# Kernel tuning notes

Hardware: AMD Instinct MI355X
Metric: run time of the kernel (lower is better)

Reference implementation:

```python
import jax
import jax.numpy as jnp
from jax import lax

D_MODEL = 2048
BATCH = 4
SEQ = 4096
DEPTH = 4

N_MIXERS = 4
DEEPNORM_ALPHA = (2.0 * DEPTH) ** 0.25
DEEPNORM_BETA = (8.0 * DEPTH) ** -0.25
LN_EPS = 1e-5
D_FF = 4 * D_MODEL
NEG_INF = -1e30

LRU_WIDTH = D_MODEL
LRU_BLOCKS = 8
LRU_BLOCK_W = LRU_WIDTH // LRU_BLOCKS
CONV_WIDTH = 4
LRU_C = 8.0

ATTN_HEAD_DIM = 128
ATTN_HEADS = D_MODEL // ATTN_HEAD_DIM
MOBA_BLOCK = 256
MOBA_TOPK = 3
MOBA_Q_CHUNK = 16
ROPE_THETA = 500000.0
ROPE_DIM = ATTN_HEAD_DIM // 4

RWKV_HEAD_DIM = 64
RWKV_HEADS = D_MODEL // RWKV_HEAD_DIM
RWKV_DECAY_LORA = 96
RWKV_AAA_LORA = 96
RWKV_GATE_LORA = 256
RWKV_LNX_EPS = 64e-5

POOL_WINDOWS = (2, 4, 8, 16)
POOL_GROUPS = len(POOL_WINDOWS)
POOL_GROUP_W = D_MODEL // POOL_GROUPS


def _layers_of(mixer):
    return len(range(mixer, DEPTH, N_MIXERS))


def _layer_norm(x, g, b):
    x32 = x.astype(jnp.float32)
    mean = jnp.mean(x32, axis=-1, keepdims=True)
    var = jnp.mean(jnp.square(x32 - mean), axis=-1, keepdims=True)
    return ((x32 - mean) * lax.rsqrt(var + LN_EPS) * g + b).astype(x.dtype)


def _sqrelu_mlp(x, w1, w2):
    h = jax.nn.relu(x @ w1)
    return (h * h) @ w2


def _linear_recurrence_combine(left, right):
    a_l, b_l = left
    a_r, b_r = right
    return a_l * a_r, a_r * b_l + b_r


def _rglru_mixer(x, w_in, conv_w, conv_b, gate_a_w, gate_a_b, gate_x_w, gate_x_b, lam, w_out):
    bsz, seqlen, _ = x.shape
    gate, u = jnp.split(x @ w_in, 2, axis=-1)
    u = lax.conv_general_dilated(
        u, conv_w[:, None, :], window_strides=(1,), padding=[(CONV_WIDTH - 1, 0)],
        dimension_numbers=("NWC", "WIO", "NWC"), feature_group_count=LRU_WIDTH) + conv_b
    ub = u.reshape(bsz, seqlen, LRU_BLOCKS, LRU_BLOCK_W)
    r = jax.nn.sigmoid((jnp.einsum("bsnw,nwv->bsnv", ub, gate_a_w) + gate_a_b).astype(jnp.float32))
    i = jax.nn.sigmoid((jnp.einsum("bsnw,nwv->bsnv", ub, gate_x_w) + gate_x_b).astype(jnp.float32))
    log_a = -LRU_C * r * jax.nn.softplus(-lam.astype(jnp.float32)).reshape(LRU_BLOCKS, LRU_BLOCK_W)
    a = jnp.exp(log_a)
    b = ub.astype(jnp.float32) * i * jnp.sqrt(-jnp.expm1(2.0 * log_a))
    _, h = lax.associative_scan(_linear_recurrence_combine, (a, b), axis=1)
    h = h.reshape(bsz, seqlen, LRU_WIDTH).astype(x.dtype)
    return (jax.nn.gelu(gate) * h) @ w_out


def _partial_rope(t, cos, sin):
    half = ROPE_DIM // 2
    t32 = t.astype(jnp.float32)
    t1, t2 = t32[..., :half], t32[..., half:ROPE_DIM]
    c, s = cos[None, :, None, :], sin[None, :, None, :]
    return jnp.concatenate([t1 * c - t2 * s, t2 * c + t1 * s, t32[..., ROPE_DIM:]], axis=-1).astype(t.dtype)


def _moba_mixer(x, w_qkv, w_out):
    bsz, seqlen, _ = x.shape
    n_blk = -(-seqlen // MOBA_BLOCK)
    pad = n_blk * MOBA_BLOCK - seqlen
    top_k = min(MOBA_TOPK, n_blk)
    qkv = (x @ w_qkv).reshape(bsz, seqlen, 3, ATTN_HEADS, ATTN_HEAD_DIM)
    q, k, v = qkv[:, :, 0], qkv[:, :, 1], qkv[:, :, 2]
    pos = jnp.arange(seqlen, dtype=jnp.float32)
    inv_freq = ROPE_THETA ** (-jnp.arange(0, ROPE_DIM, 2, dtype=jnp.float32) / ROPE_DIM)
    ang = pos[:, None] * inv_freq[None, :]
    cos, sin = jnp.cos(ang), jnp.sin(ang)
    q = (_partial_rope(q, cos, sin) * (ATTN_HEAD_DIM ** -0.5)).transpose(0, 2, 1, 3)
    k = _partial_rope(k, cos, sin).transpose(0, 2, 1, 3)
    v = v.transpose(0, 2, 1, 3)
    blk_shape = (bsz, ATTN_HEADS, n_blk, MOBA_BLOCK, ATTN_HEAD_DIM)
    k_blk = jnp.pad(k, ((0, 0), (0, 0), (0, pad), (0, 0))).reshape(blk_shape)
    v_blk = jnp.pad(v, ((0, 0), (0, 0), (0, pad), (0, 0))).reshape(blk_shape)
    k_mean = jnp.mean(k_blk.astype(jnp.float32), axis=3)
    gate = jnp.einsum("bhsd,bhnd->bhsn", q.astype(jnp.float32), k_mean)
    q_blk = jnp.arange(seqlen) // MOBA_BLOCK
    past = jnp.arange(n_blk)[None, :] < q_blk[:, None]
    gate = jnp.where(past, gate, NEG_INF)
    _, sel = lax.top_k(gate, top_k)
    sel_valid = sel < q_blk[:, None]
    b_idx = jnp.arange(bsz)[:, None, None, None]
    h_idx = jnp.arange(ATTN_HEADS)[None, :, None, None]
    key_off = jnp.arange(MOBA_BLOCK)
    n_sel = top_k * MOBA_BLOCK

    def chunk(c):
        start = c * MOBA_Q_CHUNK
        q_c = lax.dynamic_slice_in_dim(q, start, MOBA_Q_CHUNK, axis=2)
        sel_c = lax.dynamic_slice_in_dim(sel, start, MOBA_Q_CHUNK, axis=2)
        valid_c = lax.dynamic_slice_in_dim(sel_valid, start, MOBA_Q_CHUNK, axis=2)
        own = start // MOBA_BLOCK
        k_own = lax.dynamic_index_in_dim(k_blk, own, axis=2, keepdims=False)
        v_own = lax.dynamic_index_in_dim(v_blk, own, axis=2, keepdims=False)
        k_sel = k_blk[b_idx, h_idx, sel_c]
        v_sel = v_blk[b_idx, h_idx, sel_c]
        s_sel = jnp.einsum("bhcd,bhcjpd->bhcjp", q_c, k_sel, preferred_element_type=jnp.float32)
        s_sel = jnp.where(valid_c[..., None], s_sel, NEG_INF)
        s_own = jnp.einsum("bhcd,bhpd->bhcp", q_c, k_own, preferred_element_type=jnp.float32)
        q_pos = start + jnp.arange(MOBA_Q_CHUNK)
        k_pos = own * MOBA_BLOCK + key_off
        s_own = jnp.where(k_pos[None, :] <= q_pos[:, None], s_own, NEG_INF)
        s = jnp.concatenate([s_sel.reshape(bsz, ATTN_HEADS, MOBA_Q_CHUNK, n_sel), s_own], axis=-1)
        p = jax.nn.softmax(s, axis=-1).astype(v.dtype)
        p_sel = p[..., :n_sel].reshape(bsz, ATTN_HEADS, MOBA_Q_CHUNK, top_k, MOBA_BLOCK)
        p_own = p[..., n_sel:]
        return (jnp.einsum("bhcjp,bhcjpd->bhcd", p_sel, v_sel)
                + jnp.einsum("bhcp,bhpd->bhcd", p_own, v_own))

    o = lax.map(chunk, jnp.arange(seqlen // MOBA_Q_CHUNK))
    o = o.transpose(1, 0, 3, 2, 4).reshape(bsz, seqlen, ATTN_HEADS * ATTN_HEAD_DIM)
    return o @ w_out


def _token_shift(x):
    return jnp.pad(x, ((0, 0), (1, 0), (0, 0)))[:, :-1]


def _rwkv7_step(state, inp):
    r_t, w_t, k_t, v_t, kk_t, b_t = inp
    sa = jnp.einsum("bhvk,bhk->bhv", state, -kk_t)
    state = (state * w_t[:, :, None, :]
             + jnp.einsum("bhv,bhk->bhvk", sa, b_t)
             + jnp.einsum("bhv,bhk->bhvk", v_t, k_t))
    return state, jnp.einsum("bhvk,bhk->bhv", state, r_t)


def _rwkv7_mixer(x, mu, w_rkv, w0, w_w1, w_w2, a0, a_w1, a_w2, g_w1, g_w2,
                 k_k, k_a, r_k, lnx_g, lnx_b, w_out):
    f32 = jnp.float32
    bsz, seqlen, _ = x.shape
    hs = (bsz, seqlen, RWKV_HEADS, RWKV_HEAD_DIM)
    xx = _token_shift(x) - x
    x_rkv = x[:, :, None, :] + xx[:, :, None, :] * mu[:3]
    rkv = jnp.einsum("bsgd,gde->bsge", x_rkv, w_rkv)
    r, k, v = rkv[:, :, 0], rkv[:, :, 1], rkv[:, :, 2]
    xw = x + xx * mu[3]
    xa = x + xx * mu[4]
    xg = x + xx * mu[5]
    w_log = -jax.nn.softplus(-(w0 + jnp.tanh(xw @ w_w1) @ w_w2).astype(f32)) - 0.5
    decay = jnp.exp(-jnp.exp(w_log)).reshape(hs)
    a = jax.nn.sigmoid((a0 + (xa @ a_w1) @ a_w2).astype(f32))
    g = jax.nn.sigmoid(xg @ g_w1) @ g_w2
    kk = (k * k_k).astype(f32).reshape(hs)
    kk = kk / jnp.maximum(jnp.sqrt(jnp.sum(kk * kk, axis=-1, keepdims=True)), 1e-12)
    k32 = (k.astype(f32) * (1.0 + (a - 1.0) * k_a)).reshape(hs)
    r32 = r.astype(f32).reshape(hs)
    v32 = v.astype(f32).reshape(hs)
    b = kk * a.reshape(hs)
    xs = tuple(jnp.moveaxis(t, 1, 0) for t in (r32, decay, k32, v32, kk, b))
    state0 = jnp.zeros((bsz, RWKV_HEADS, RWKV_HEAD_DIM, RWKV_HEAD_DIM), f32)
    _, y = lax.scan(_rwkv7_step, state0, xs)
    y = jnp.moveaxis(y, 0, 1)
    mean = jnp.mean(y, axis=-1, keepdims=True)
    var = jnp.mean(jnp.square(y - mean), axis=-1, keepdims=True)
    y = ((y - mean) * lax.rsqrt(var + RWKV_LNX_EPS)).reshape(bsz, seqlen, D_MODEL) * lnx_g + lnx_b
    bonus = jnp.sum(r32 * k32 * r_k, axis=-1, keepdims=True) * v32
    y = y + bonus.reshape(bsz, seqlen, D_MODEL)
    return (y.astype(x.dtype) * g) @ w_out


def _pool_mixer(x, w_pool, pool_scale):
    bsz, seqlen, _ = x.shape
    x32 = x.astype(jnp.float32)
    csum = jnp.pad(jnp.cumsum(x32, axis=1), ((0, 0), (1, 0), (0, 0)))
    t = jnp.arange(seqlen)
    groups = []
    for gi, w in enumerate(POOL_WINDOWS):
        sl = slice(gi * POOL_GROUP_W, (gi + 1) * POOL_GROUP_W)
        upper = csum[:, 1:, sl]
        lower = jnp.pad(csum[:, :seqlen - w + 1, sl], ((0, 0), (w - 1, 0), (0, 0)))
        count = jnp.minimum(t + 1, w).astype(jnp.float32)[None, :, None]
        groups.append((upper - lower) / count - x32[:, :, sl])
    pooled = jnp.stack(groups, axis=2).astype(x.dtype)
    y = jnp.einsum("bsgc,gce->bsge", pooled, w_pool).reshape(bsz, seqlen, D_MODEL)
    return y * pool_scale


def setup_inputs(seed: int = 0) -> dict:
    key = jax.random.key(seed)
    keys = list(jax.random.split(key, 48))
    f32 = jnp.float32

    def nrm(shape, scale):
        return jax.random.normal(keys.pop(), shape, f32) * scale

    def uni(shape, lo, hi):
        return jax.random.uniform(keys.pop(), shape, f32, lo, hi)

    n_a, n_b, n_c, n_d = (_layers_of(m) for m in range(N_MIXERS))
    D, R = D_MODEL, LRU_WIDTH
    beta = DEEPNORM_BETA
    u = uni((n_a, R), 0.9, 0.999)
    a_base = u ** (1.0 / LRU_C)
    return {
        "x": nrm((BATCH, SEQ, D), 1.0),
        "ln_g": 1.0 + nrm((DEPTH, 2, D), 0.05),
        "ln_b": nrm((DEPTH, 2, D), 0.01),
        "mlp_w1": nrm((DEPTH, D, D_FF), D ** -0.5),
        "mlp_w2": nrm((DEPTH, D_FF, D), D_FF ** -0.5 * beta),
        "rg_w_in": nrm((n_a, D, 2 * R), D ** -0.5),
        "rg_conv_w": nrm((n_a, CONV_WIDTH, R), CONV_WIDTH ** -0.5),
        "rg_conv_b": nrm((n_a, R), 0.01),
        "rg_gate_a_w": nrm((n_a, LRU_BLOCKS, LRU_BLOCK_W, LRU_BLOCK_W), LRU_BLOCK_W ** -0.5),
        "rg_gate_a_b": nrm((n_a, LRU_BLOCKS, LRU_BLOCK_W), 0.01),
        "rg_gate_x_w": nrm((n_a, LRU_BLOCKS, LRU_BLOCK_W, LRU_BLOCK_W), LRU_BLOCK_W ** -0.5),
# ... rest of the reference not shown
```

## Files before the change

### kernel.hip

```cpp
#include <hip/hip_runtime.h>
#include <hip/hip_cooperative_groups.h>
#include <cstdio>
namespace cg = cooperative_groups;

#define LAS __attribute__((address_space(3)))
typedef unsigned short bf16_t;
typedef short bf16x8 __attribute__((ext_vector_type(8)));
typedef float f32x4 __attribute__((ext_vector_type(4)));
typedef float f32x2 __attribute__((ext_vector_type(2)));
typedef unsigned u32x4 __attribute__((ext_vector_type(4)));
typedef unsigned u32x2 __attribute__((ext_vector_type(2)));
typedef __bf16 bfv2 __attribute__((ext_vector_type(2)));
#define DI __device__ __forceinline__

constexpr int T = 16384, D = 2048, SEQ = 4096, DFF = 8192;
constexpr float ALPHA = 1.6817928305074290f;
constexpr float LN_EPS = 1e-5f;

constexpr size_t SZ_DD = (size_t)D * D * 2;
constexpr size_t O_W1T = 0;
constexpr size_t O_W2T = O_W1T + 4 * (size_t)DFF * D * 2;
constexpr size_t O_WIN = O_W2T + 4 * (size_t)DFF * D * 2;
constexpr size_t O_GATES = O_WIN + (size_t)4096 * D * 2;
constexpr size_t O_RGOUT = O_GATES + (size_t)8 * 512 * 256 * 2;
// ... 350 lines not shown
DI void rg_conv_phase(int tid_, int bid_, const bf16_t* gu, bf16_t* uc, const float* cw, const float* cb) {
    const size_t n8 = (size_t)T * D / 8;
    const size_t stride = (size_t)gridDim.x * 512;
    constexpr int U = 4;
    for (size_t ib = (size_t)bid_ * 512 + tid_; ib < n8; ib += stride * U) {
        u32x4 uu[U][4];
#pragma unroll
        for (int u = 0; u < U; ++u) {
            const size_t i = ib + u * stride;
            const int t = (int)(i >> 8), c = (int)(i & 255) * 8, s = t & (SEQ - 1);
#pragma unroll
            for (int j = 0; j < 4; ++j)
                uu[u][j] = (i < n8 && s - 3 + j >= 0) ? *(const u32x4*)(gu + (size_t)(t - 3 + j) * 4096 + 2048 + c) : (u32x4){0u, 0u, 0u, 0u};
        }
#pragma unroll
        for (int u = 0; u < U; ++u) {
            const size_t i = ib + u * stride;
            if (i >= n8) break;
            const int c = (int)(i & 255) * 8;
            float a[8];
            { const f32x4 b0 = *(const f32x4*)(cb + c), b1 = *(const f32x4*)(cb + c + 4);
#pragma unroll
              for (int e = 0; e < 4; ++e) { a[e] = b0[e]; a[4 + e] = b1[e]; } }
#pragma unroll
            for (int j = 0; j < 4; ++j) {
                const u32x4 q = uu[u][j];
                const f32x4 w0 = *(const f32x4*)(cw + j * D + c), w1 = *(const f32x4*)(cw + j * D + c + 4);
                a[0] += w0[0] * bflo(q[0]); a[1] += w0[1] * bfhi(q[0]); a[2] += w0[2] * bflo(q[1]); a[3] += w0[3] * bfhi(q[1]);
                a[4] += w1[0] * bflo(q[2]); a[5] += w1[1] * bfhi(q[2]); a[6] += w1[2] * bflo(q[3]); a[7] += w1[3] * bfhi(q[3]);
            }
            u32x4 o = {pk_bf16(a[0], a[1]), pk_bf16(a[2], a[3]), pk_bf16(a[4], a[5]), pk_bf16(a[6], a[7])};
            *(u32x4*)(uc + i * 8) = o;
        }
    }
}
DI void rg_ab(float rpre, float ipre, float u, float ba, float bx, float sp8, float& a, float& b) {
    const float r = sigmoidf_(rpre + ba), ii = sigmoidf_(ipre + bx);
    const float la = -sp8 * r;
    a = __expf(la);
    const float x2 = 2.f * la;
    const float om = (x2 > -0.05f) ? -x2 * (1.f + x2 * (0.5f + x2 * (0.16666667f + x2 * 0.041666668f))) : 1.f - a * a;
    b = u * ii * __builtin_amdgcn_sqrtf(om);
}
template <int MODE>
DI void rg_scan_phase(int tid_, int bid_, const Params& p, const bf16_t* gates, const bf16_t* uc, const bf16_t* gu, float* agg, bf16_t* outg) {
    constexpr int CH = 32;
    const float* gab = p.in[9]; const float* gxb = p.in[11]; const float* lam = p.in[12];
    for (int item = bid_; item < 4 * 128 * 2; item += gridDim.x) {
        const int cg2 = item & 1, chunk = (item >> 1) & 127, b = item >> 8;
        const int ch = cg2 * 1024 + tid_ * 2;
        const int n = ch >> 8, v = ch & 255;
        const f32x2 ba = *(const f32x2*)(gab + ch), bx = *(const f32x2*)(gxb + ch), lm = *(const f32x2*)(lam + ch);
        const float sp0 = 8.f * log1pf(expf(-lm[0])), sp1 = 8.f * log1pf(expf(-lm[1]));
        float h0 = 0.f, h1 = 0.f, P0 = 1.f, P1 = 1.f;
        if (MODE == 1) {
            for (int c0 = 0; c0 < chunk; c0 += 16) {
                f32x4 gv[16];
#pragma unroll
                for (int j = 0; j < 16; ++j) gv[j] = (c0 + j < chunk) ? *(const f32x4*)(agg + (((size_t)b * 128 + c0 + j) * D + ch) * 2) : (f32x4){1.f, 0.f, 1.f, 0.f};
#pragma unroll
                for (int j = 0; j < 16; ++j) { h0 = gv[j][0] * h0 + gv[j][1]; h1 = gv[j][2] * h1 + gv[j][3]; }
            }
        }
        const size_t t0 = (size_t)b * SEQ + (size_t)chunk * CH;
        constexpr int UB = 32;
        for (int tb = 0; tb < CH; tb += UB) {
            unsigned rpv[UB], ipv[UB], uuv[UB], ggv[UB];
#pragma unroll
            for (int j = 0; j < UB; ++j) {
                const size_t t = t0 + tb + j;
                rpv[j] = *(const unsigned*)(gates + t * 4096 + n * 512 + v);
                ipv[j] = *(const unsigned*)(gates + t * 4096 + n * 512 + 256 + v);
                uuv[j] = *(const unsigned*)(uc + t * D + ch);
                if (MODE == 1) ggv[j] = *(const unsigned*)(gu + t * 4096 + ch);
            }
#pragma unroll
            for (int j = 0; j < UB; ++j) {
                const size_t t = t0 + tb + j;
                float a0, b0, a1, b1;
                rg_ab(bflo(rpv[j]), bflo(ipv[j]), bflo(uuv[j]), ba[0], bx[0], sp0, a0, b0);
                rg_ab(bfhi(rpv[j]), bfhi(ipv[j]), bfhi(uuv[j]), ba[1], bx[1], sp1, a1, b1);
                h0 = a0 * h0 + b0; h1 = a1 * h1 + b1;
                if (MODE == 0) { P0 *= a0; P1 *= a1; }
                else *(unsigned*)(outg + t * D + ch) = pk_bf16(gelu_tanh(bflo(ggv[j])) * h0, gelu_tanh(bfhi(ggv[j])) * h1);
            }
        }
        if (MODE == 0) { f32x4 o = {P0, h0, P1, h1}; *(f32x4*)(agg + (((size_t)b * 128 + chunk) * D + ch) * 2) = o; }
    }
}

DI void kmean_phase(int tid_, int bid_, bf16_t* Qx, bf16_t* Kx, float* kmean, const float* ctab, const float* stab, unsigned char* smem) {
    float* redA = (float*)smem;
    float* redB = redA + 1024;
    const int tid = tid_;
    for (int item = bid_; item < 1024; item += gridDim.x) {
        const int blk = item & 15, h = (item >> 4) & 15, b = item >> 8;
        {
            const int i = tid & 15, rg = tid >> 4;
            float s1 = 0.f, s2 = 0.f;
            bf16_t k1v[8], k2v[8], q1v[8], q2v[8]; float cv[8], sv[8];
#pragma unroll
            for (int r = 0; r < 8; ++r) {
                const int pos = blk * 256 + rg * 8 + r;
                const size_t o = ((size_t)b * SEQ + pos) * D + h * 128 + i;
                cv[r] = ctab[pos * 16 + i]; sv[r] = stab[pos * 16 + i];
                k1v[r] = Kx[o]; k2v[r] = Kx[o + 16]; q1v[r] = Qx[o]; q2v[r] = Qx[o + 16];
            }
#pragma unroll
            for (int r = 0; r < 8; ++r) {
                const int pos = blk * 256 + rg * 8 + r;
                const size_t o = ((size_t)b * SEQ + pos) * D + h * 128 + i;
                const float c = cv[r], sn = sv[r];
                const float k1 = bf2f(k1v[r]), k2 = bf2f(k2v[r]);
                const bf16_t k1r = f2bf(k1 * c - k2 * sn), k2r = f2bf(k2 * c + k1 * sn);
                Kx[o] = k1r; Kx[o + 16] = k2r; s1 += bf2f(k1r); s2 += bf2f(k2r);
                const float q1 = bf2f(q1v[r]), q2 = bf2f(q2v[r]);
                Qx[o] = f2bf(q1 * c - q2 * sn); Qx[o + 16] = f2bf(q2 * c + q1 * sn);
            }
            redA[rg * 32 + i] = s1; redA[rg * 32 + 16 + i] = s2;
        }
        {
            const int dp = tid & 63, rg = tid >> 6;
            if (dp >= 16) {
                const bf16_t* base = Kx + ((size_t)b * SEQ + blk * 256 + rg * 32) * D + h * 128 + dp * 2;
                float s0 = 0.f, s1 = 0.f;
                unsigned uv[32];
#pragma unroll
                for (int r = 0; r < 32; ++r) uv[r] = *(const unsigned*)(base + (size_t)r * D);
#pragma unroll
                for (int r = 0; r < 32; ++r) { s0 += bflo(uv[r]); s1 += bfhi(uv[r]); }
                redB[rg * 128 + dp * 2] = s0; redB[rg * 128 + dp * 2 + 1] = s1;
            }
        }
        __syncthreads();
        if (tid < 128) {
            float s = 0.f;
            if (tid < 32) { for (int r = 0; r < 32; ++r) s += redA[r * 32 + tid]; }
            else { for (int r = 0; r < 8; ++r) s += redB[r * 128 + tid]; }
            kmean[(size_t)item * 128 + tid] = s * (1.f / 256.f);
        }
        __syncthreads();
    }
}

DI void attn_phase(int tid_, int bid_, const bf16_t* Q, const bf16_t* Kx, const bf16_t* VT, bf16_t* O, const float* kmean, unsigned char* smem) {
    constexpr int KB_STRIDE = 288, VB_STRIDE = 160;
    constexpr int KBUF = 64 * KB_STRIDE, VBUF = 128 * VB_STRIDE;
    constexpr float QC = 0.08838834764831845f * 1.4426950408889634f;
    constexpr float THR_RAW = 8.0f / 0.08838834764831845f;
#define KBUFP(bi) (smem + (bi) * KBUF)
#define VBUFP(bi) (smem + 2 * KBUF + (bi) * VBUF)
    float* km = (float*)(smem + 2 * KBUF + 2 * VBUF);
    const int tid = tid_, wid = tid >> 6, lane = tid & 63, fr = lane & 15, fq = lane >> 4;
    for (int idx = bid_; idx < 2048; idx += gridDim.x) {
        const int bh = idx & 63, jj = idx >> 6, sub = jj & 3, rnd = jj >> 2;
        const int r2 = rnd >> 1, half = rnd & 1;
        const int qb = (r2 == 0) ? sub : (r2 == 1) ? (7 - sub) : (r2 == 2) ? (8 + sub) : (15 - sub);
        const int b = bh >> 4, h = bh & 15;
        const size_t tok0 = (size_t)b * SEQ;
        const int qloc = half * 128 + wid * 16 + fr;
        { const f32x4 kv = *(const f32x4*)(kmean + (size_t)bh * 2048 + tid * 4); *(f32x4*)(km + tid * 4) = kv; }
        bf16x8 qf[4];
#pragma unroll
        for (int dc = 0; dc < 4; ++dc) qf[dc] = *(const bf16x8*)(Q + (tok0 + qb * 256 + qloc) * D + h * 128 + dc * 32 + fq * 8);
        __syncthreads();
        const int ntile = qb * 4 + (half ? 4 : 2);
        const int kr0 = tid >> 4, kc0 = tid & 15;
        const int vr0 = tid >> 3, vc0 = tid & 7;
        u32x4 kreg0[2], vreg0[2], kreg1[2], vreg1[2];
        auto gload = [&](int tt, u32x4 (&kreg)[2], u32x4 (&vreg)[2]) {
            const int key0 = tt * 64;
#pragma unroll
            for (int i = 0; i < 2; ++i) {
                kreg[i] = *(const u32x4*)(Kx + (tok0 + key0 + kr0 + i * 32) * D + h * 128 + kc0 * 8);
                vreg[i] = *(const u32x4*)(VT + (size_t)(h * 128 + vr0 + i * 64) * T + tok0 + key0 + vc0 * 8);
            }
        };
        auto lstore = [&](int bi, const u32x4 (&kreg)[2], const u32x4 (&vreg)[2]) {
#pragma unroll
            for (int i = 0; i < 2; ++i) {
                *(u32x4*)(KBUFP(bi) + (kr0 + i * 32) * KB_STRIDE + kc0 * 16) = kreg[i];
                {
                    unsigned char* vrow = VBUFP(bi) + (vr0 + i * 64) * VB_STRIDE + (vc0 >> 2) * 64;
                    const int c = vc0 & 3, p0 = ((c & 1) * 2) * 16 + (c >> 1) * 8;
                    u32x2 lo = {vreg[i][0], vreg[i][1]}, hi = {vreg[i][2], vreg[i][3]};
                    *(u32x2*)(vrow + p0) = lo; *(u32x2*)(vrow + p0 + 16) = hi;
                }
            }
        };
        gload(0, kreg0, vreg0);
        if (1 < ntile) gload(1, kreg1, vreg1);
        unsigned mask = 0u;
        {
            float v0 = -3e38f, v1 = -3e38f, v2 = -3e38f; int i0 = -1, i1 = -1, i2 = -1;
            for (int j = 0; j < qb; ++j) {
                float g = 0.f;
#pragma unroll
                for (int dc = 0; dc < 4; ++dc) {
                    const f32x4 ka = *(const f32x4*)(km + j * 128 + dc * 32 + fq * 8), kb2 = *(const f32x4*)(km + j * 128 + dc * 32 + fq * 8 + 4);
#pragma unroll
                    for (int e = 0; e < 4; ++e) { g += bf2f((bf16_t)qf[dc][e]) * ka[e]; g += bf2f((bf16_t)qf[dc][4 + e]) * kb2[e]; }
                }
                g = xsum_fq(g);
                if (g > v0) { v2 = v1; i2 = i1; v1 = v0; i1 = i0; v0 = g; i0 = j; }
                else if (g > v1) { v2 = v1; i2 = i1; v1 = g; i1 = j; }
                else if (g > v2) { v2 = g; i2 = j; }
            }
            if (i0 >= 0) mask |= 1u << i0;
            if (i1 >= 0) mask |= 1u << i1;
            if (i2 >= 0) mask |= 1u << i2;
        }
        float mrun = -1e30f, lrun = 0.f;
        f32x4 oacc[8];
#pragma unroll
        for (int dt = 0; dt < 8; ++dt) oacc[dt] = (f32x4){0.f, 0.f, 0.f, 0.f};
        auto compute = [&](int tt, int bi) {
            const int kb = tt >> 2, kt64 = tt & 3;
            const bool own = (kb == qb);
            const bool actq = own ? true : (((mask >> kb) & 1u) != 0u);
            const bool doit = own ? (kt64 * 64 <= half * 128 + wid * 16 + 15) : (__any((int)actq) != 0);
            if (doit) {
                f32x4 sacc[4];
#pragma unroll
                for (int kt = 0; kt < 4; ++kt) sacc[kt] = (f32x4){0.f, 0.f, 0.f, 0.f};
#pragma unroll
                for (int dc = 0; dc < 4; ++dc)
#pragma unroll
                    for (int kt = 0; kt < 4; ++kt) {
                        const bf16x8 kf = *(const bf16x8*)(KBUFP(bi) + (kt * 16 + fr) * KB_STRIDE + dc * 64 + fq * 16);
                        sacc[kt] = __builtin_amdgcn_mfma_f32_16x16x32_bf16(kf, qf[dc], sacc[kt], 0, 0, 0);
                    }
                const int lim = own ? (qloc - kt64 * 64 - fq * 4) : (actq ? 1000 : -1000);
                float mx = -1e30f;
#pragma unroll
                for (int kt = 0; kt < 4; ++kt)
#pragma unroll
                    for (int r = 0; r < 4; ++r) {
                        const float sv = (kt * 16 + r <= lim) ? sacc[kt][r] : -__builtin_inff();
                        sacc[kt][r] = sv; mx = fmaxf(mx, sv);
                    }
                mx = xmax_fq(mx);
                if (__any((int)(mx > mrun + THR_RAW))) {
                    const float mnew = fmaxf(mrun, mx);
                    const float alpha = __builtin_amdgcn_exp2f((mrun - mnew) * QC);
                    mrun = mnew;
                    lrun *= alpha;
#pragma unroll
                    for (int dt = 0; dt < 8; ++dt) oacc[dt] *= alpha;
                }
                const float mneg = -mrun * QC;
                float ps = 0.f;
#pragma unroll
                for (int kt = 0; kt < 4; ++kt)
#pragma unroll
                    for (int r = 0; r < 4; ++r) { const float pe = __builtin_amdgcn_exp2f(__builtin_fmaf(sacc[kt][r], QC, mneg)); sacc[kt][r] = pe; ps += pe; }
                lrun += ps;
                bf16x8 pf[2];
#pragma unroll
                for (int ks = 0; ks < 2; ++ks) {
                    u32x4 w = {pk_bf16(sacc[2 * ks][0], sacc[2 * ks][1]), pk_bf16(sacc[2 * ks][2], sacc[2 * ks][3]),
                               pk_bf16(sacc[2 * ks + 1][0], sacc[2 * ks + 1][1]), pk_bf16(sacc[2 * ks + 1][2], sacc[2 * ks + 1][3])};
                    pf[ks] = __builtin_bit_cast(bf16x8, w);
                }
#pragma unroll
                for (int ks = 0; ks < 2; ++ks)
#pragma unroll
                    for (int dt = 0; dt < 8; ++dt) {
                        const bf16x8 vf = *(const bf16x8*)(VBUFP(bi) + (dt * 16 + fr) * VB_STRIDE + ks * 64 + fq * 16);
                        oacc[dt] = __builtin_amdgcn_mfma_f32_16x16x32_bf16(vf, pf[ks], oacc[dt], 0, 0, 0);
                    }
            }
        };
        lstore(0, kreg0, vreg0);
        __syncthreads();
        for (int tt = 0; tt < ntile; tt += 2) {
            if (tt + 2 < ntile) gload(tt + 2, kreg0, vreg0);
            compute(tt, 0);
            if (tt + 1 < ntile) lstore(1, kreg1, vreg1);
            lds_barrier();
            if (tt + 1 < ntile) {
                if (tt + 3 < ntile) gload(tt + 3, kreg1, vreg1);
                compute(tt + 1, 1);
                if (tt + 2 < ntile) lstore(0, kreg0, vreg0);
                lds_barrier();
            }
        }
        __syncthreads();
        {
            const float lt = xsum_fq(lrun);
            const float inv = 1.f / lt;
            bf16_t* orow = O + (tok0 + qb * 256 + qloc) * D + h * 128 + fq * 4;
#pragma unroll
            for (int dt = 0; dt < 8; ++dt) {
                const f32x4 o = oacc[dt] * inv;
                u32x2 w = {pk_bf16(o[0], o[1]), pk_bf16(o[2], o[3])};
                *(u32x2*)(orow + dt * 16) = w;
            }
        }
    }
#undef KBUFP
#undef VBUFP
}

DI void rwkv_mix_phase(int tid_, int bid_, const float* x, const float* mu, bf16_t* slots) {
    const size_t n4 = (size_t)T * D / 4;
    const size_t stride = (size_t)gridDim.x * 512;
    constexpr int U = 8;
    for (size_t ib = (size_t)bid_ * 512 + tid_; ib < n4; ib += stride * U) {
        f32x4 xv[U], xp[U];
#pragma unroll
        for (int u = 0; u < U; ++u) {
            const size_t i = ib + u * stride;
            const int t = (int)(i >> 9), s_ = t & (SEQ - 1);
            xv[u] = (i < n4) ? *(const f32x4*)(x + i * 4) : (f32x4){0.f, 0.f, 0.f, 0.f};
            xp[u] = (i < n4 && s_ > 0) ? *(const f32x4*)(x + i * 4 - D) : (f32x4){0.f, 0.f, 0.f, 0.f};
        }
#pragma unroll
        for (int u = 0; u < U; ++u) {
            const size_t i = ib + u * stride;
            if (i >= n4) break;
            const int c = (int)(i & 511) * 4;
            const f32x4 xx = xp[u] - xv[u];
#pragma unroll
            for (int k = 0; k < 6; ++k) {
                const f32x4 m = *(const f32x4*)(mu + k * D + c);
                const f32x4 o = xv[u] + xx * m;
                u32x2 w = {pk_bf16(o[0], o[1]), pk_bf16(o[2], o[3])};
                *(u32x2*)((unsigned char*)slots + k * SLOT + i * 8) = w;
            }
        }
    }
}
DI float softplusf_(float y) { return fmaxf(y, 0.f) + __logf(1.f + __expf(-fabsf(y))); }
DI void rwkv_prep_phase(int tid_, int bid_, const Params& p, unsigned char* sl, float* scal) {
    bf16_t* R = (bf16_t*)(sl + 6 * SLOT); bf16_t* Kk = (bf16_t*)(sl + 7 * SLOT);
    const bf16_t* WP = (const bf16_t*)(sl + 0 * SLOT); bf16_t* AP = (bf16_t*)(sl + 1 * SLOT);
    bf16_t* KX = (bf16_t*)(sl + 3 * SLOT); float* WD = (float*)(sl + 4 * SLOT);
    const float* w0 = p.in[18]; const float* a0 = p.in[21]; const float* k_k = p.in[26]; const float* k_a = p.in[27]; const float* r_k = p.in[28];
    float* BR = scal; float* KR = scal + (size_t)T * 32; float* BO = scal + (size_t)2 * T * 32;
    const int lane = tid_ & 63, wid = tid_ >> 6;
    constexpr int U = 16;
    for (int grp = bid_ * 8 + wid; grp < T * 32 / U; grp += gridDim.x * 8) {
        const int item0 = grp * U;
        const int h0 = item0 & 31; const size_t t = (size_t)(item0 >> 5);
        const size_t o0 = t * D + h0 * 64 + lane;
        bf16_t rr[U], kr_[U], wpr[U], apr[U];
#pragma unroll
        for (int u = 0; u < U; ++u) { rr[u] = R[o0 + u * 64]; kr_[u] = Kk[o0 + u * 64]; wpr[u] = WP[o0 + u * 64]; apr[u] = AP[o0 + u * 64]; }
#pragma unroll
        for (int u = 0; u < U; ++u) {
            const int c = (h0 + u) * 64 + lane; const size_t o = o0 + u * 64;
            const float r = bf2f(rr[u]), k = bf2f(kr_[u]), wp = bf2f(wpr[u]), ap = bf2f(apr[u]);
            const float wlog = -softplusf_(-(w0[c] + wp)) - 0.5f;
            const float dec = __expf(-__expf(wlog));
            const float a = __builtin_amdgcn_rcpf(1.f + __expf(-(a0[c] + ap)));
            float kk = k * k_k[c];
            kk = kk * fminf(__builtin_amdgcn_rsqf(wave_sum(kk * kk)), 1e12f);
            const float kx = k * (1.f + (a - 1.f) * k_a[c]);
            const float bb = kk * a;
            const float br = wave_sum(bb * r), kr = wave_sum(kx * r), bo = wave_sum(r * kx * r_k[c]);
            R[o] = f2bf(dec * r); Kk[o] = f2bf(-kk); AP[o] = f2bf(bb); KX[o] = f2bf(kx); WD[o] = dec;
            if (lane == 0) { BR[item0 + u] = br; KR[item0 + u] = kr; BO[item0 + u] = bo; }
        }
    }
}
DI float dpp_sum8(float v) {
    v += __int_as_float(__builtin_amdgcn_update_dpp(0, __float_as_int(v), 0xB1, 0xF, 0xF, false));
    v += __int_as_float(__builtin_amdgcn_update_dpp(0, __float_as_int(v), 0x4E, 0xF, 0xF, false));
    v += __int_as_float(__builtin_amdgcn_update_dpp(0, __float_as_int(v), 0x141, 0xF, 0xF, false));
    return v;
}
DI void rwkv_scan_phase(int tid_, int bid_, unsigned char* sl, const float* scal, unsigned char* smem) {
    constexpr int TC = 32;
    constexpr int OFF_BB = TC * 128, OFF_KX = OFF_BB + TC * 64, OFF_W = OFF_KX + TC * 64, OFF_V = OFF_W + TC * 64, OFF_SC = OFF_V + TC * 32, BUF_F = OFF_SC + TC * 2;
    constexpr int NCH = SEQ / TC;
#define SBUF(i) ((float*)smem + (i) * BUF_F)
    const bf16_t* NKK = (const bf16_t*)(sl + 7 * SLOT); const bf16_t* WR = (const bf16_t*)(sl + 6 * SLOT);
    const bf16_t* BB = (const bf16_t*)(sl + 1 * SLOT); const bf16_t* KX = (const bf16_t*)(sl + 3 * SLOT);
    const float* WD = (const float*)(sl + 4 * SLOT); const bf16_t* V = (const bf16_t*)(sl + 8 * SLOT);
    bf16_t* Y = (bf16_t*)(sl + 0 * SLOT);
    const float* BR = scal; const float* KR = scal + (size_t)T * 32;
    const int tid = tid_, wid = tid >> 6, lane = tid & 63;
    for (int item = bid_; item < 256; item += gridDim.x) {
        const int half = item & 1, h = (item >> 1) & 31, b = item >> 6;
        const size_t tok0 = (size_t)b * SEQ;
        if (wid >= 4) {
            const int lt = tid - 256, lt_t = lt >> 3, lt_c = lt & 7;
            u32x4 r_nk, r_wr, r_bb, r_kx, r_v = {0u, 0u, 0u, 0u}; f32x4 r_w0, r_w1; float r_s = 0.f;
            auto gload = [&](int c) {
                const size_t tb = tok0 + (size_t)c * TC;
                const size_t o = (tb + lt_t) * D + h * 64 + lt_c * 8;
                r_nk = *(const u32x4*)(NKK + o); r_wr = *(const u32x4*)(WR + o); r_bb = *(const u32x4*)(BB + o); r_kx = *(const u32x4*)(KX + o);
                r_w0 = *(const f32x4*)(WD + (tb + (lt >> 4)) * D + h * 64 + (lt & 15) * 4);
                r_w1 = *(const f32x4*)(WD + (tb + 16 + (lt >> 4)) * D + h * 64 + (lt & 15) * 4);
                if (lt < 128) r_v = *(const u32x4*)(V + (tb + (lt >> 2)) * D + h * 64 + half * 32 + (lt & 3) * 8);
                else if (lt < 192) { const int i = lt - 128; r_s = ((i & 1) ? KR : BR)[(tb + (i >> 1)) * 32 + h]; }
            };
            auto lstore = [&](float* F) {
                float* pp = F + lt_t * 128 + lt_c * 16;
#pragma unroll
                for (int j = 0; j < 4; ++j) { f32x4 q = {bflo(r_nk[j]), bflo(r_wr[j]), bfhi(r_nk[j]), bfhi(r_wr[j])}; *(f32x4*)(pp + j * 4) = q; }
                { float* d = F + OFF_BB + lt_t * 64 + lt_c * 8;
                  f32x4 lo = {bflo(r_bb[0]), bfhi(r_bb[0]), bflo(r_bb[1]), bfhi(r_bb[1])}, hi = {bflo(r_bb[2]), bfhi(r_bb[2]), bflo(r_bb[3]), bfhi(r_bb[3])};
                  *(f32x4*)d = lo; *(f32x4*)(d + 4) = hi; }
                { float* d = F + OFF_KX + lt_t * 64 + lt_c * 8;
                  f32x4 lo = {bflo(r_kx[0]), bfhi(r_kx[0]), bflo(r_kx[1]), bfhi(r_kx[1])}, hi = {bflo(r_kx[2]), bfhi(r_kx[2]), bflo(r_kx[3]), bfhi(r_kx[3])};
                  *(f32x4*)d = lo; *(f32x4*)(d + 4) = hi; }
                *(f32x4*)(F + OFF_W + (lt >> 4) * 64 + (lt & 15) * 4) = r_w0;
                *(f32x4*)(F + OFF_W + (16 + (lt >> 4)) * 64 + (lt & 15) * 4) = r_w1;
                if (lt < 128) { float* d = F + OFF_V + (lt >> 2) * 32 + (lt & 3) * 8;
                  f32x4 lo = {bflo(r_v[0]), bfhi(r_v[0]), bflo(r_v[1]), bfhi(r_v[1])}, hi = {bflo(r_v[2]), bfhi(r_v[2]), bflo(r_v[3]), bfhi(r_v[3])};
                  *(f32x4*)d = lo; *(f32x4*)(d + 4) = hi; }
                else if (lt < 192) F[OFF_SC + (lt - 128)] = r_s;
            };
            gload(0); lstore(SBUF(0)); gload(1);
            __syncthreads();
            for (int c = 0; c < NCH; ++c) {
                if (c + 1 < NCH) lstore(SBUF((c + 1) & 1));
                if (c + 2 < NCH) gload(c + 2);
                lds_barrier();
            }
        } else {
            const int kq = lane & 7, rl = wid * 8 + (lane >> 3);
            f32x2 st[4];
#pragma unroll
            for (int j = 0; j < 4; ++j) st[j] = (f32x2){0.f, 0.f};
            bf16_t* yp = Y + (tok0 + kq) * D + h * 64 + half * 32 + rl;
            __syncthreads();
            struct Ops { f32x4 pq[4], b0, b1, k0, k1, w0, w1; float vv; f32x2 sc; };
            for (int c = 0; c < NCH; ++c) {
                const float* F = SBUF(c & 1);
                const float* fp = F + kq * 16;
                const float* fb = F + OFF_BB + kq * 8;
                auto ld = [&](Ops& o, int t) {
#pragma unroll
                    for (int j = 0; j < 4; ++j) o.pq[j] = *(const f32x4*)(fp + t * 128 + j * 4);
                    o.b0 = *(const f32x4*)(fb + t * 64); o.b1 = *(const f32x4*)(fb + t * 64 + 4);
                    o.k0 = *(const f32x4*)(fb + (OFF_KX - OFF_BB) + t * 64); o.k1 = *(const f32x4*)(fb + (OFF_KX - OFF_BB) + t * 64 + 4);
                    o.w0 = *(const f32x4*)(fb + (OFF_W - OFF_BB) + t * 64); o.w1 = *(const f32x4*)(fb + (OFF_W - OFF_BB) + t * 64 + 4);
                    o.vv = F[OFF_V + t * 32 + rl]; o.sc = *(const f32x2*)(F + OFF_SC + t * 2);
                };
                auto dots = [&](const Ops& o) -> f32x2 {
                    f32x2 acc = {0.f, 0.f}, acc2 = {0.f, 0.f};
#pragma unroll
                    for (int j = 0; j < 4; ++j) {
                        acc += st[j][0] * (f32x2){o.pq[j][0], o.pq[j][1]};
                        acc2 += st[j][1] * (f32x2){o.pq[j][2], o.pq[j][3]};
// ... 297 lines not shown
```

Measured before the change: 8.287 ms.

## Process full 256-query block per work item with two query tiles per wave

Each attention work item now covers a whole 256-query MoBA block: every wave handles two 16-query tiles, so each K/V tile loaded into LDS feeds twice as many MFMAs and the work-item count halves. This removes the duplicated K/V streaming that came from splitting each block into two halves. The prefetch depth drops from two register sets to one, and register pressure roughly doubles for accumulators, which risks lower occupancy or spills. The first half of the own block now also iterates over key tiles it does not need, and load balance gets coarser with fewer work items.

```diff
diff --git a/kernel.hip b/kernel.hip
--- a/kernel.hip
+++ b/kernel.hip
@@ -526,22 +526,23 @@
 #define VBUFP(bi) (smem + 2 * KBUF + (bi) * VBUF)
     float* km = (float*)(smem + 2 * KBUF + 2 * VBUF);
     const int tid = tid_, wid = tid >> 6, lane = tid & 63, fr = lane & 15, fq = lane >> 4;
-    for (int idx = bid_; idx < 2048; idx += gridDim.x) {
-        const int bh = idx & 63, jj = idx >> 6, sub = jj & 3, rnd = jj >> 2;
-        const int r2 = rnd >> 1, half = rnd & 1;
+    for (int idx = bid_; idx < 1024; idx += gridDim.x) {
+        const int bh = idx & 63, jj = idx >> 6, sub = jj & 3, r2 = jj >> 2;
         const int qb = (r2 == 0) ? sub : (r2 == 1) ? (7 - sub) : (r2 == 2) ? (8 + sub) : (15 - sub);
         const int b = bh >> 4, h = bh & 15;
         const size_t tok0 = (size_t)b * SEQ;
-        const int qloc = half * 128 + wid * 16 + fr;
+        const int qloc0 = wid * 32 + fr;
         { const f32x4 kv = *(const f32x4*)(kmean + (size_t)bh * 2048 + tid * 4); *(f32x4*)(km + tid * 4) = kv; }
-        bf16x8 qf[4];
-#pragma unroll
-        for (int dc = 0; dc < 4; ++dc) qf[dc] = *(const bf16x8*)(Q + (tok0 + qb * 256 + qloc) * D + h * 128 + dc * 32 + fq * 8);
+        bf16x8 qf[2][4];
+#pragma unroll
+        for (int qt = 0; qt < 2; ++qt)
+#pragma unroll
+            for (int dc = 0; dc < 4; ++dc) qf[qt][dc] = *(const bf16x8*)(Q + (tok0 + qb * 256 + qloc0 + qt * 16) * D + h * 128 + dc * 32 + fq * 8);
         __syncthreads();
-        const int ntile = qb * 4 + (half ? 4 : 2);
+        const int ntile = (qb + 1) * 4;
         const int kr0 = tid >> 4, kc0 = tid & 15;
         const int vr0 = tid >> 3, vc0 = tid & 7;
-        u32x4 kreg0[2], vreg0[2], kreg1[2], vreg1[2];
+        u32x4 kreg0[2], vreg0[2];
         auto gload = [&](int tt, u32x4 (&kreg)[2], u32x4 (&vreg)[2]) {
             const int key0 = tt * 64;
 #pragma unroll
@@ -563,9 +564,9 @@
             }
         };
         gload(0, kreg0, vreg0);
-        if (1 < ntile) gload(1, kreg1, vreg1);
-        unsigned mask = 0u;
-        {
+        unsigned mask[2];
+#pragma unroll
+        for (int qt = 0; qt < 2; ++qt) {
             float v0 = -3e38f, v1 = -3e38f, v2 = -3e38f; int i0 = -1, i1 = -1, i2 = -1;
             for (int j = 0; j < qb; ++j) {
                 float g = 0.f;
@@ -573,100 +574,114 @@
                 for (int dc = 0; dc < 4; ++dc) {
                     const f32x4 ka = *(const f32x4*)(km + j * 128 + dc * 32 + fq * 8), kb2 = *(const f32x4*)(km + j * 128 + dc * 32 + fq * 8 + 4);
 #pragma unroll
-                    for (int e = 0; e < 4; ++e) { g += bf2f((bf16_t)qf[dc][e]) * ka[e]; g += bf2f((bf16_t)qf[dc][4 + e]) * kb2[e]; }
+                    for (int e = 0; e < 4; ++e) { g += bf2f((bf16_t)qf[qt][dc][e]) * ka[e]; g += bf2f((bf16_t)qf[qt][dc][4 + e]) * kb2[e]; }
                 }
                 g = xsum_fq(g);
                 if (g > v0) { v2 = v1; i2 = i1; v1 = v0; i1 = i0; v0 = g; i0 = j; }
                 else if (g > v1) { v2 = v1; i2 = i1; v1 = g; i1 = j; }
                 else if (g > v2) { v2 = g; i2 = j; }
             }
-            if (i0 >= 0) mask |= 1u << i0;
-            if (i1 >= 0) mask |= 1u << i1;
-            if (i2 >= 0) mask |= 1u << i2;
-        }
-        float mrun = -1e30f, lrun = 0.f;
-        f32x4 oacc[8];
-#pragma unroll
-        for (int dt = 0; dt < 8; ++dt) oacc[dt] = (f32x4){0.f, 0.f, 0.f, 0.f};
+            unsigned mk = 0u;
+            if (i0 >= 0) mk |= 1u << i0;
+            if (i1 >= 0) mk |= 1u << i1;
+            if (i2 >= 0) mk |= 1u << i2;
+            mask[qt] = mk;
+        }
+        float mrun[2] = {-1e30f, -1e30f}, lrun[2] = {0.f, 0.f};
+        f32x4 oacc[2][8];
+#pragma unroll
+        for (int qt = 0; qt < 2; ++qt)
+#pragma unroll
+            for (int dt = 0; dt < 8; ++dt) oacc[qt][dt] = (f32x4){0.f, 0.f, 0.f, 0.f};
         auto compute = [&](int tt, int bi) {
             const int kb = tt >> 2, kt64 = tt & 3;
             const bool own = (kb == qb);
-            const bool actq = own ? true : (((mask >> kb) & 1u) != 0u);
-            const bool doit = own ? (kt64 * 64 <= half * 128 + wid * 16 + 15) : (__any((int)actq) != 0);
+            bool actq[2];
+#pragma unroll
+            for (int qt = 0; qt < 2; ++qt) actq[qt] = own ? true : (((mask[qt] >> kb) & 1u) != 0u);
+            const bool doit = own ? (kt64 * 64 <= wid * 32 + 31) : (__any((int)(actq[0] || actq[1])) != 0);
             if (doit) {
-                f32x4 sacc[4];
-#pragma unroll
-                for (int kt = 0; kt < 4; ++kt) sacc[kt] = (f32x4){0.f, 0.f, 0.f, 0.f};
+                f32x4 sacc[2][4];
+#pragma unroll
+                for (int qt = 0; qt < 2; ++qt)
+#pragma unroll
+                    for (int kt = 0; kt < 4; ++kt) sacc[qt][kt] = (f32x4){0.f, 0.f, 0.f, 0.f};
 #pragma unroll
                 for (int dc = 0; dc < 4; ++dc)
 #pragma unroll
                     for (int kt = 0; kt < 4; ++kt) {
                         const bf16x8 kf = *(const bf16x8*)(KBUFP(bi) + (kt * 16 + fr) * KB_STRIDE + dc * 64 + fq * 16);
-                        sacc[kt] = __builtin_amdgcn_mfma_f32_16x16x32_bf16(kf, qf[dc], sacc[kt], 0, 0, 0);
+#pragma unroll
+                        for (int qt = 0; qt < 2; ++qt) sacc[qt][kt] = __builtin_amdgcn_mfma_f32_16x16x32_bf16(kf, qf[qt][dc], sacc[qt][kt], 0, 0, 0);
                     }
-                const int lim = own ? (qloc - kt64 * 64 - fq * 4) : (actq ? 1000 : -1000);
-                float mx = -1e30f;
-#pragma unroll
-                for (int kt = 0; kt < 4; ++kt)
-#pragma unroll
-                    for (int r = 0; r < 4; ++r) {
-                        const float sv = (kt * 16 + r <= lim) ? sacc[kt][r] : -__builtin_inff();
-                        sacc[kt][r] = sv; mx = fmaxf(mx, sv);
+                bf16x8 pf[2][2];
+#pragma unroll
+                for (int qt = 0; qt < 2; ++qt) {
+                    const int lim = own ? (qloc0 + qt * 16 - kt64 * 64 - fq * 4) : (actq[qt] ? 1000 : -1000);
+                    float mx = -1e30f;
+#pragma unroll
+                    for (int kt = 0; kt < 4; ++kt)
+#pragma unroll
+                        for (int r = 0; r < 4; ++r) {
+                            const float sv = (kt * 16 + r <= lim) ? sacc[qt][kt][r] : -__builtin_inff();
+                            sacc[qt][kt][r] = sv; mx = fmaxf(mx, sv);
+                        }
+                    mx = xmax_fq(mx);
+                    if (__any((int)(mx > mrun[qt] + THR_RAW))) {
+                        const float mnew = fmaxf(mrun[qt], mx);
+                        const float alpha = __builtin_amdgcn_exp2f((mrun[qt] - mnew) * QC);
+                        mrun[qt] = mnew;
+                        lrun[qt] *= alpha;
+#pragma unroll
+                        for (int dt = 0; dt < 8; ++dt) oacc[qt][dt] *= alpha;
                     }
-                mx = xmax_fq(mx);
-                if (__any((int)(mx > mrun + THR_RAW))) {
-                    const float mnew = fmaxf(mrun, mx);
-                    const float alpha = __builtin_amdgcn_exp2f((mrun - mnew) * QC);
-                    mrun = mnew;
-                    lrun *= alpha;
-#pragma unroll
-                    for (int dt = 0; dt < 8; ++dt) oacc[dt] *= alpha;
-                }
-                const float mneg = -mrun * QC;
-                float ps = 0.f;
-#pragma unroll
-                for (int kt = 0; kt < 4; ++kt)
-#pragma unroll
-                    for (int r = 0; r < 4; ++r) { const float pe = __builtin_amdgcn_exp2f(__builtin_fmaf(sacc[kt][r], QC, mneg)); sacc[kt][r] = pe; ps += pe; }
-                lrun += ps;
-                bf16x8 pf[2];
-#pragma unroll
-                for (int ks = 0; ks < 2; ++ks) {
-                    u32x4 w = {pk_bf16(sacc[2 * ks][0], sacc[2 * ks][1]), pk_bf16(sacc[2 * ks][2], sacc[2 * ks][3]),
-                               pk_bf16(sacc[2 * ks + 1][0], sacc[2 * ks + 1][1]), pk_bf16(sacc[2 * ks + 1][2], sacc[2 * ks + 1][3])};
-                    pf[ks] = __builtin_bit_cast(bf16x8, w);
+                    const float mneg = -mrun[qt] * QC;
+                    float ps = 0.f;
+#pragma unroll
+                    for (int kt = 0; kt < 4; ++kt)
+#pragma unroll
+                        for (int r = 0; r < 4; ++r) { const float pe = __builtin_amdgcn_exp2f(__builtin_fmaf(sacc[qt][kt][r], QC, mneg)); sacc[qt][kt][r] = pe; ps += pe; }
+                    lrun[qt] += ps;
+#pragma unroll
+                    for (int ks = 0; ks < 2; ++ks) {
+                        u32x4 w = {pk_bf16(sacc[qt][2 * ks][0], sacc[qt][2 * ks][1]), pk_bf16(sacc[qt][2 * ks][2], sacc[qt][2 * ks][3]),
+                                   pk_bf16(sacc[qt][2 * ks + 1][0], sacc[qt][2 * ks + 1][1]), pk_bf16(sacc[qt][2 * ks + 1][2], sacc[qt][2 * ks + 1][3])};
+                        pf[qt][ks] = __builtin_bit_cast(bf16x8, w);
+                    }
                 }
 #pragma unroll
                 for (int ks = 0; ks < 2; ++ks)
 #pragma unroll
                     for (int dt = 0; dt < 8; ++dt) {
                         const bf16x8 vf = *(const bf16x8*)(VBUFP(bi) + (dt * 16 + fr) * VB_STRIDE + ks * 64 + fq * 16);
-                        oacc[dt] = __builtin_amdgcn_mfma_f32_16x16x32_bf16(vf, pf[ks], oacc[dt], 0, 0, 0);
+#pragma unroll
+                        for (int qt = 0; qt < 2; ++qt) oacc[qt][dt] = __builtin_amdgcn_mfma_f32_16x16x32_bf16(vf, pf[qt][ks], oacc[qt][dt], 0, 0, 0);
                     }
             }
         };
         lstore(0, kreg0, vreg0);
         __syncthreads();
         for (int tt = 0; tt < ntile; tt += 2) {
-            if (tt + 2 < ntile) gload(tt + 2, kreg0, vreg0);
+            if (tt + 1 < ntile) gload(tt + 1, kreg0, vreg0);
             compute(tt, 0);
-            if (tt + 1 < ntile) lstore(1, kreg1, vreg1);
+            if (tt + 1 < ntile) lstore(1, kreg0, vreg0);
             lds_barrier();
             if (tt + 1 < ntile) {
-                if (tt + 3 < ntile) gload(tt + 3, kreg1, vreg1);
+                if (tt + 2 < ntile) gload(tt + 2, kreg0, vreg0);
                 compute(tt + 1, 1);
                 if (tt + 2 < ntile) lstore(0, kreg0, vreg0);
                 lds_barrier();
             }
         }
         __syncthreads();
-        {
-            const float lt = xsum_fq(lrun);
+#pragma unroll
+        for (int qt = 0; qt < 2; ++qt) {
+            const float lt = xsum_fq(lrun[qt]);
             const float inv = 1.f / lt;
-            bf16_t* orow = O + (tok0 + qb * 256 + qloc) * D + h * 128 + fq * 4;
+            bf16_t* orow = O + (tok0 + qb * 256 + qloc0 + qt * 16) * D + h * 128 + fq * 4;
 #pragma unroll
             for (int dt = 0; dt < 8; ++dt) {
-                const f32x4 o = oacc[dt] * inv;
+                const f32x4 o = oacc[qt][dt] * inv;
                 u32x2 w = {pk_bf16(o[0], o[1]), pk_bf16(o[2], o[3])};
                 *(u32x2*)(orow + dt * 16) = w;
             }
```

New measurement: 8.190 ms. About the same (-1.2%).
